# Kernel optimization log

Hardware: AMD Instinct MI355X
Metric: run time of the kernel (lower is better)

Reference implementation:

```python
"""One inference step of a 1-layer hybrid streaming encoder (parallel head groups, Hymba style).

Each layer is pre-RMSNorm. A single combined input projection produces, for the mixing width
D_MIX = D_MODEL, the q/k/v of a forgetting-attention head group (FoX, 16 heads), per-head
forget-gate logits, and the q/k/v of a stick-breaking-attention head group (16 heads). Each
group's output is RMS-normalised with its own gain, the groups are concatenated, and one output
projection writes back to the residual. It is followed by a pre-RMSNorm SwiGLU FFN, and a final
RMSNorm is applied at the end.

Inputs:
  x_prompt        (BATCH, SEQ, D_MODEL)        first frames of BATCH new streams (positions 0..SEQ-1)
  x_sample        (DEC_BATCH, DEC_SEQ, D_MODEL) next frames of DEC_BATCH running streams
  cache_fox_k     (DEPTH, DEC_BATCH, PAST_LEN, H_FOX, HEAD_DIM)
  cache_fox_v     (DEPTH, DEC_BATCH, PAST_LEN, H_FOX, HEAD_DIM)
  cache_fox_logf  (DEPTH, DEC_BATCH, PAST_LEN, H_FOX)   log forget value per cached row / head
  cache_sb_k      (DEPTH, DEC_BATCH, PAST_LEN, H_SB, HEAD_DIM)
  cache_sb_v      (DEPTH, DEC_BATCH, PAST_LEN, H_SB, HEAD_DIM)
  weights (stacked over DEPTH, except final_norm)

Returns the tuple
  (y_prompt        (BATCH, SEQ, D_MODEL),
   y_sample        (DEC_BATCH, DEC_SEQ, D_MODEL),
   new_p_fox_k     (DEPTH, BATCH, SEQ, H_FOX, HEAD_DIM),
   new_p_fox_v     (DEPTH, BATCH, SEQ, H_FOX, HEAD_DIM),
   new_p_fox_logf  (DEPTH, BATCH, SEQ, H_FOX),
   new_p_sb_k      (DEPTH, BATCH, SEQ, H_SB, HEAD_DIM),
   new_p_sb_v      (DEPTH, BATCH, SEQ, H_SB, HEAD_DIM),
   new_s_fox_k     (DEPTH, DEC_BATCH, DEC_SEQ, H_FOX, HEAD_DIM),
   new_s_fox_v     (DEPTH, DEC_BATCH, DEC_SEQ, H_FOX, HEAD_DIM),
   new_s_fox_logf  (DEPTH, DEC_BATCH, DEC_SEQ, H_FOX),
   new_s_sb_k      (DEPTH, DEC_BATCH, DEC_SEQ, H_SB, HEAD_DIM),
   new_s_sb_v      (DEPTH, DEC_BATCH, DEC_SEQ, H_SB, HEAD_DIM))
"""
import jax, jax.numpy as jnp
from jax import lax
import numpy as np

D_MODEL = 4096
BATCH = 8
SEQ = 2048
DEPTH = 1
DEC_BATCH = 16
DEC_SEQ = 32
PAST_LEN = 1024

Q_BLOCK = 128
HEAD_DIM = 128
N_HEADS = D_MODEL // HEAD_DIM
H_FOX = N_HEADS // 2
H_SB = N_HEADS - H_FOX
W_FOX = H_FOX * HEAD_DIM
W_SB = H_SB * HEAD_DIM
D_MIX = W_FOX + W_SB
D_IN = 3 * W_FOX + H_FOX + 3 * W_SB
D_FF = ((8 * D_MODEL // 3 + 255) // 256) * 256
EPS = 1e-6
NEG_INF = -1e30
FORGET_BIAS_INIT = 2.0


def _rmsnorm(x, g):
    x32 = x.astype(jnp.float32)
    y = x32 * lax.rsqrt(jnp.mean(x32 * x32, axis=-1, keepdims=True) + EPS)
    return (y * g.astype(jnp.float32)).astype(x.dtype)


def _project(h, w_in, b_forget):
    """Single combined input projection, columns partitioned among both head groups."""
    b, t = h.shape[:2]
    z = h @ w_in
    cuts = np.cumsum([W_FOX, W_FOX, W_FOX, H_FOX, W_SB, W_SB]).tolist()
    qf, kf, vf, fl, qs, ks, vs = jnp.split(z, cuts, axis=-1)
    r_fox = lambda a: a.reshape(b, t, H_FOX, HEAD_DIM)
    r_sb = lambda a: a.reshape(b, t, H_SB, HEAD_DIM)
    logf = jax.nn.log_sigmoid(fl.astype(jnp.float32) + b_forget.astype(jnp.float32))
    return r_fox(qf), r_fox(kf), r_fox(vf), logf, r_sb(qs), r_sb(ks), r_sb(vs)


def _fox_attend(q, k, v, cq, ck, qpos, kpos):
    """Forgetting attention. q (B,Tq,H,D); k,v (B,Tk,H,D); cq (B,Tq,H), ck (B,Tk,H) cumulative log-forget;
    logit[t,s] = q.k/sqrt(d) + (c_t - c_s) = q.k/sqrt(d) + sum_{s<j<=t} log f_j, causal s <= t."""
    s = jnp.einsum('bqhd,bkhd->bhqk', q, k).astype(jnp.float32) * (HEAD_DIM ** -0.5)
    cq32 = jnp.transpose(cq.astype(jnp.float32), (0, 2, 1))
    ck32 = jnp.transpose(ck.astype(jnp.float32), (0, 2, 1))
    s = s + (cq32[..., :, None] - ck32[..., None, :])
    mask = kpos[None, :] <= qpos[:, None]
    s = jnp.where(mask, s, NEG_INF)
    p = jax.nn.softmax(s, axis=-1)
    return jnp.einsum('bhqk,bkhd->bqhd', p.astype(v.dtype), v)


def _sb_attend(q, k, v, qpos, kpos):
    """Stick-breaking attention, strictly causal (s < t):
    A[t,s] = sigmoid(z_ts) * prod_{s<j<t} (1 - sigmoid(z_tj)), computed in log space."""
    z = jnp.einsum('bqhd,bkhd->bhqk', q, k).astype(jnp.float32) * (HEAD_DIM ** -0.5)
    mask = kpos[None, :] < qpos[:, None]
    log_1mb = jnp.where(mask, jax.nn.log_sigmoid(-z), 0.0)
    between = lax.cumsum(log_1mb, axis=3, reverse=True) - log_1mb
    a = jnp.where(mask, jnp.exp(jax.nn.log_sigmoid(z) + between), 0.0)
    return jnp.einsum('bhqk,bkhd->bqhd', a.astype(v.dtype), v)


def _to_blocks(a):
    """(B,T,...) -> (T//Q_BLOCK, B, Q_BLOCK, ...)"""
    b, t = a.shape[:2]
    a = a.reshape((b, t // Q_BLOCK, Q_BLOCK) + a.shape[2:])
    return jnp.moveaxis(a, 1, 0)


def _from_blocks(a):
    """(NB, B, Q_BLOCK, ...) -> (B, NB*Q_BLOCK, ...)"""
    a = jnp.moveaxis(a, 0, 1)
    return a.reshape((a.shape[0], a.shape[1] * a.shape[2]) + a.shape[3:])


def _merge_groups(o_fox, o_sb, g_fox, g_sb, w_out):
    """Per-group RMSNorm, concat over head groups, one output projection."""
    b, t = o_fox.shape[:2]
    a = _rmsnorm(o_fox.reshape(b, t, W_FOX), g_fox)
    s = _rmsnorm(o_sb.reshape(b, t, W_SB), g_sb)
    return jnp.concatenate([a, s], axis=-1) @ w_out


def _swiglu(h, w_gate, w_up, w_down):
    return (jax.nn.silu(h @ w_gate) * (h @ w_up)) @ w_down


def setup_inputs(seed: int = 0) -> dict:
    key = jax.random.key(seed)
    ks = jax.random.split(key, 20)
    f32 = jnp.float32
    nrm = lambda k, shape, scale: jax.random.normal(k, shape, f32) * scale
    cache_kv_fox = (DEPTH, DEC_BATCH, PAST_LEN, H_FOX, HEAD_DIM)
    cache_kv_sb = (DEPTH, DEC_BATCH, PAST_LEN, H_SB, HEAD_DIM)
    return {
        "x_prompt": nrm(ks[0], (BATCH, SEQ, D_MODEL), 1.0),
        "x_sample": nrm(ks[1], (DEC_BATCH, DEC_SEQ, D_MODEL), 1.0),
        "cache_fox_k": nrm(ks[2], cache_kv_fox, 1.0),
        "cache_fox_v": nrm(ks[3], cache_kv_fox, 1.0),
        "cache_fox_logf": jax.nn.log_sigmoid(FORGET_BIAS_INIT + nrm(ks[4], (DEPTH, DEC_BATCH, PAST_LEN, H_FOX), 1.0)),
        "cache_sb_k": nrm(ks[5], cache_kv_sb, 1.0),
        "cache_sb_v": nrm(ks[6], cache_kv_sb, 1.0),
        "attn_norm": 1.0 + nrm(ks[7], (DEPTH, D_MODEL), 0.01),
        "w_in": nrm(ks[8], (DEPTH, D_MODEL, D_IN), D_MODEL ** -0.5),
        "b_forget": FORGET_BIAS_INIT + nrm(ks[9], (DEPTH, H_FOX), 0.1),
        "out_norm_fox": 1.0 + nrm(ks[10], (DEPTH, W_FOX), 0.01),
        "out_norm_sb": 1.0 + nrm(ks[11], (DEPTH, W_SB), 0.01),
        "w_out": nrm(ks[12], (DEPTH, D_MIX, D_MODEL), D_MIX ** -0.5),
        "ffn_norm": 1.0 + nrm(ks[13], (DEPTH, D_MODEL), 0.01),
        "w_gate": nrm(ks[14], (DEPTH, D_MODEL, D_FF), D_MODEL ** -0.5),
        "w_up": nrm(ks[15], (DEPTH, D_MODEL, D_FF), D_MODEL ** -0.5),
        "w_down": nrm(ks[16], (DEPTH, D_FF, D_MODEL), D_FF ** -0.5),
        "final_norm": 1.0 + nrm(ks[17], (D_MODEL,), 0.01),
    }


def reference(x_prompt, x_sample, cache_fox_k, cache_fox_v, cache_fox_logf, cache_sb_k, cache_sb_v,
              attn_norm, w_in, b_forget, out_norm_fox, out_norm_sb, w_out,
              ffn_norm, w_gate, w_up, w_down, final_norm):
    xp, xs = x_prompt, x_sample
    t_p = xp.shape[1]
    t_s = xs.shape[1]
    past = cache_fox_k.shape[2]
    pos_p = jnp.arange(t_p, dtype=jnp.int32)
    pos_all = jnp.arange(past + t_s, dtype=jnp.int32)
    pos_q_s = past + jnp.arange(t_s, dtype=jnp.int32)

    p_fk, p_fv, p_fl, p_sk, p_sv = [], [], [], [], []
    s_fk, s_fv, s_fl, s_sk, s_sv = [], [], [], [], []
    for l in range(DEPTH):
        hp = _rmsnorm(xp, attn_norm[l])
        qf, kf, vf, lf, qsb, ksb, vsb = _project(hp, w_in[l], b_forget[l])
        cf = jnp.cumsum(lf, axis=1)
        o_fox = _from_blocks(lax.map(
            lambda blk: _fox_attend(blk[0], kf, vf, blk[1], cf, blk[2], pos_p),
            (_to_blocks(qf), _to_blocks(cf), pos_p.reshape(-1, Q_BLOCK))))
        o_sb = _from_blocks(lax.map(
            lambda blk: _sb_attend(blk[0], ksb, vsb, blk[1], pos_p),
            (_to_blocks(qsb), pos_p.reshape(-1, Q_BLOCK))))
        xp = xp + _merge_groups(o_fox, o_sb, out_norm_fox[l], out_norm_sb[l], w_out[l])
        xp = xp + _swiglu(_rmsnorm(xp, ffn_norm[l]), w_gate[l], w_up[l], w_down[l])
        p_fk.append(kf); p_fv.append(vf); p_fl.append(lf); p_sk.append(ksb); p_sv.append(vsb)

        hs = _rmsnorm(xs, attn_norm[l])
        qf2, kf2, vf2, lf2, qsb2, ksb2, vsb2 = _project(hs, w_in[l], b_forget[l])
        kf_all = jnp.concatenate([cache_fox_k[l], kf2], axis=1)
        vf_all = jnp.concatenate([cache_fox_v[l], vf2], axis=1)
        cf_all = jnp.cumsum(jnp.concatenate([cache_fox_logf[l].astype(jnp.float32), lf2], axis=1), axis=1)
        ksb_all = jnp.concatenate([cache_sb_k[l], ksb2], axis=1)
        vsb_all = jnp.concatenate([cache_sb_v[l], vsb2], axis=1)
        o_fox2 = _fox_attend(qf2, kf_all, vf_all, cf_all[:, past:], cf_all, pos_q_s, pos_all)
        o_sb2 = _sb_attend(qsb2, ksb_all, vsb_all, pos_q_s, pos_all)
        xs = xs + _merge_groups(o_fox2, o_sb2, out_norm_fox[l], out_norm_sb[l], w_out[l])
        xs = xs + _swiglu(_rmsnorm(xs, ffn_norm[l]), w_gate[l], w_up[l], w_down[l])
        s_fk.append(kf2); s_fv.append(vf2); s_fl.append(lf2); s_sk.append(ksb2); s_sv.append(vsb2)

    y_prompt = _rmsnorm(xp, final_norm)
    y_sample = _rmsnorm(xs, final_norm)
    return (y_prompt, y_sample,
            jnp.stack(p_fk), jnp.stack(p_fv), jnp.stack(p_fl), jnp.stack(p_sk), jnp.stack(p_sv),
            jnp.stack(s_fk), jnp.stack(s_fv), jnp.stack(s_fl), jnp.stack(s_sk), jnp.stack(s_sv))
```

## Files before the change

### kernel.hip

```cpp
#include <hip/hip_runtime.h>
#include <cstdio>
#include <cstdint>

#ifndef MK_N_LAUNCHES
#define MK_N_LAUNCHES 1
#endif

#define GAS __attribute__((address_space(1)))
#define LAS __attribute__((address_space(3)))
typedef unsigned short bf16;
typedef unsigned v4u __attribute__((ext_vector_type(4)));
typedef unsigned v2u __attribute__((ext_vector_type(2)));
typedef float f32x4 __attribute__((ext_vector_type(4)));
typedef float f32x16 __attribute__((ext_vector_type(16)));
typedef short bf16x8 __attribute__((ext_vector_type(8)));
typedef short s16x4 __attribute__((ext_vector_type(4)));
typedef GAS unsigned gu32;

constexpr int DM = 4096, NB = 8, SEQ = 2048, DB = 16, DS = 32, PAST = 1024, HD = 128, NHG = 16;
constexpr int WG = NHG * HD;
constexpr int DFF = 11008;
constexpr int MP = NB * SEQ, MS = DB * DS, MT = MP + MS;
constexpr int DIN = 3 * WG + NHG + 3 * WG;
constexpr int NIN = 6 * WG + 256;
// ... 220 lines not shown
#pragma unroll
            for (int ai = 0; ai < 2; ++ai)
#pragma unroll
                for (int m = 0; m < 4; ++m) { bf16_t* rowp = base + (size_t)(row0 + ai * HALF + m * 16) * DM;
#pragma unroll
                    for (int bj = 0; bj < 2; ++bj) { const f32x4 v0 = acc[ai][bj][m][0] * QSCALE, v1 = acc[ai][bj][m][1] * QSCALE;
                        v4u w; w.x = cvt_pk_bf16(v0[0], v0[1]); w.y = cvt_pk_bf16(v0[2], v0[3]); w.z = cvt_pk_bf16(v1[0], v1[1]); w.w = cvt_pk_bf16(v1[2], v1[3]);
                        *(v4u*)(rowp + bj * HALF) = w; } }
        } else {
            const int kvi = (seg == 1) ? 0 : (seg == 2) ? 1 : (seg == 4) ? 2 : 3;
            bf16_t* kvb = KV + (size_t)kvi * (KV_STRIDE / 2) + cseg;
            float* ob = out + (prompt ? O_PFK + (size_t)kvi * ((size_t)MP * WG) + (kvi >= 2 ? (size_t)MP * NHG : 0)
                                      : O_SFK + (size_t)kvi * ((size_t)MS * WG) + (kvi >= 2 ? (size_t)MS * NHG : 0)) + cseg;
#pragma unroll
            for (int ai = 0; ai < 2; ++ai)
#pragma unroll
                for (int m = 0; m < 4; ++m) { const int row = row0 + ai * HALF + m * 16; const int rs = row - MP;
                    const int kvrow = prompt ? row : MP + (rs >> 5) * TKS + PAST + (rs & 31);
                    const int orow = prompt ? row : rs;
                    bf16_t* rowp = kvb + (size_t)kvrow * WG; float* op = ob + (size_t)orow * WG;
#pragma unroll
                    for (int bj = 0; bj < 2; ++bj) { const f32x4 v0 = acc[ai][bj][m][0], v1 = acc[ai][bj][m][1];
                        v4u w; w.x = cvt_pk_bf16(v0[0], v0[1]); w.y = cvt_pk_bf16(v0[2], v0[3]); w.z = cvt_pk_bf16(v1[0], v1[1]); w.w = cvt_pk_bf16(v1[2], v1[3]);
                        *(v4u*)(rowp + bj * HALF) = w; if (!prompt) { *(f32x4*)(op + bj * HALF) = v0; *(f32x4*)(op + bj * HALF + 4) = v1; } } }
        }
    }
};
struct EpiX2 {
    static constexpr bool PERM = true;
    const float* rp; const float* rs; bf16_t* X2; float* ssq;
    __device__ __forceinline__ void operator()(const f32x4 (&acc)[2][2][4][2], const Unit& u, int wr, int wc, int fr, int fq) const {
        const int row0 = u.pm * BM + wr * 64 + fr, col0 = u.pn * BM + wc * 32 + 8 * fq;
        const bool prompt = u.pm < (MP / BM);
#pragma unroll
        for (int ai = 0; ai < 2; ++ai)
#pragma unroll
            for (int m = 0; m < 4; ++m) { const int row = row0 + ai * HALF + m * 16;
                const float* rr = (prompt ? rp + (size_t)row * DM : rs + (size_t)(row - MP) * DM) + col0; bf16_t* op = X2 + (size_t)row * DM + col0;
                f32x4 rv[2][2];
#pragma unroll
                for (int bj = 0; bj < 2; ++bj)
#pragma unroll
                    for (int n = 0; n < 2; ++n) rv[bj][n] = *(const f32x4*)(rr + bj * HALF + n * 4);
                float s = 0.f;
#pragma unroll
                for (int bj = 0; bj < 2; ++bj) { const f32x4 v0 = acc[ai][bj][m][0] + rv[bj][0], v1 = acc[ai][bj][m][1] + rv[bj][1];
                    s += (v0[0] * v0[0] + v0[1] * v0[1]) + (v0[2] * v0[2] + v0[3] * v0[3]) + (v1[0] * v1[0] + v1[1] * v1[1]) + (v1[2] * v1[2] + v1[3] * v1[3]);
// ... 35 lines not shown
struct EpiGlu {
    static constexpr bool PERM = true;
    bf16_t* ACT; const float* ssq;
    __device__ __forceinline__ void operator()(const f32x4 (&acc)[2][2][4][2], const Unit& u, int wr, int wc, int fr, int fq) const {
        const int row0 = u.pm * BM + wr * 64 + fr, col0 = u.pn * HALF + wc * 32 + 8 * fq;
#pragma unroll
        for (int ai = 0; ai < 2; ++ai)
#pragma unroll
            for (int m = 0; m < 4; ++m) { const int row = row0 + ai * HALF + m * 16; bf16_t* rowp = ACT + (size_t)row * DFF + col0; float r[8];
                const float rstd = rsqrtf(ssq[row] * (1.f / DM) + EPS);
#pragma unroll
                for (int n = 0; n < 2; ++n)
#pragma unroll
                    for (int j = 0; j < 4; ++j) { const float g = acc[ai][0][m][n][j] * rstd, up = acc[ai][1][m][n][j] * rstd;
                        r[n * 4 + j] = g * __builtin_amdgcn_rcpf(1.0f + __builtin_amdgcn_exp2f(-g * LOG2E)) * up; }
                v4u w; w.x = cvt_pk_bf16(r[0], r[1]); w.y = cvt_pk_bf16(r[2], r[3]); w.z = cvt_pk_bf16(r[4], r[5]); w.w = cvt_pk_bf16(r[6], r[7]);
                *(v4u*)rowp = w; }
    }
};
}

namespace att {
constexpr int SHM_V = 16384, SHM_K = 16384;
constexpr int OFF_V = 0, OFF_K = 2 * SHM_V, OFF_WS = 4 * 16384, OFF_U = OFF_WS + NWAVES * 256, OFF_SCAN = OFF_U + (2048 + 64) * 4, ATT_LDS = OFF_SCAN + 64;
static_assert(ATT_LDS <= RING_BYTES, "attention LDS");
#define KSWZ(row, colB) ((row) * 256 + ((colB) ^ (((row) & 7) << 4)))
#define SBAR() __builtin_amdgcn_sched_barrier(0)
__device__ __forceinline__ int slot32(int k) { return (k & 3) | (((k >> 2) & 3) << 3) | (((k >> 4) & 1) << 2); }
__device__ __forceinline__ int v_st(int k, int c) { const int kk = (k & ~0xC) | ((k & 4) << 1) | ((k & 8) >> 1); return ((kk >> 3) * 4 + (c >> 5)) * 512 + ((kk & 7) * 32 + (c & 31)) * 2; }
__device__ __forceinline__ int v_rd_base(int lane) { return ((lane & 3) << 3) | (((lane >> 2) & 3) << 6) | (((lane >> 4) & 1) << 5) | (((lane >> 5) & 1) << 8); }
constexpr int v_rd_off(int d0, int ks, int half) { return d0 * 512 + ks * 4096 + half * 2048; }
__device__ __forceinline__ int crow(int r, int hi) { return (r & 3) + 8 * (r >> 2) + 4 * hi; }
__device__ __forceinline__ float partner(float x, int hi) { auto rr = __builtin_amdgcn_permlane32_swap(__float_as_uint(x), __float_as_uint(x), false, false); return __uint_as_float(hi ? rr[0] : rr[1]); }

__device__ __forceinline__ void qkt(f32x16& p0, f32x16& p1, LAS const unsigned char* Kt, int r32, int hi, const bf16x8* qr) {
    p0 = f32x16{}; p1 = f32x16{};
    LAS const unsigned char* kb[4];
#pragma unroll
    for (int dd = 0; dd < 4; ++dd) kb[dd] = Kt + KSWZ(r32, (dd * 16 + hi * 8) * 2);
#pragma unroll
    for (int d0 = 0; d0 < 8; ++d0) { LAS const unsigned char* a = kb[d0 & 3] + (d0 >> 2) * 128;
        const bf16x8 b0 = *(LAS const bf16x8*)a;
        const bf16x8 b1 = *(LAS const bf16x8*)(a + 32 * 256);
        p0 = __builtin_amdgcn_mfma_f32_32x32x16_bf16(b0, qr[d0], p0, 0, 0, 0);
        p1 = __builtin_amdgcn_mfma_f32_32x32x16_bf16(b1, qr[d0], p1, 0, 0, 0); }
}
__device__ __forceinline__ void pv_tile(f32x16* o, int vb0, bf16x8 pa0, bf16x8 pa1, bf16x8 pa2, bf16x8 pa3) {
#define TRRD(dst, off) asm volatile("ds_read_b64_tr_b16 %0, %1 offset:%2" : "=&v"(dst) : "v"(vb0), "i"(off) : "memory")
#define PV_D0(d0) do { s16x4 l0, l1, l2, l3, h0, h1, h2, h3; constexpr int b_ = v_rd_off(d0, 0, 0); \
        TRRD(l0, b_); TRRD(h0, b_ + 2048); TRRD(l1, b_ + 4096); TRRD(h1, b_ + 6144); TRRD(l2, b_ + 8192); TRRD(h2, b_ + 10240); TRRD(l3, b_ + 12288); TRRD(h3, b_ + 14336); \
        asm volatile("s_waitcnt lgkmcnt(0)" ::: "memory"); SBAR(); \
        o[d0] = __builtin_amdgcn_mfma_f32_32x32x16_bf16(pa0, (bf16x8){l0[0], l0[1], l0[2], l0[3], h0[0], h0[1], h0[2], h0[3]}, o[d0], 0, 0, 0); \
        o[d0] = __builtin_amdgcn_mfma_f32_32x32x16_bf16(pa1, (bf16x8){l1[0], l1[1], l1[2], l1[3], h1[0], h1[1], h1[2], h1[3]}, o[d0], 0, 0, 0); \
        o[d0] = __builtin_amdgcn_mfma_f32_32x32x16_bf16(pa2, (bf16x8){l2[0], l2[1], l2[2], l2[3], h2[0], h2[1], h2[2], h2[3]}, o[d0], 0, 0, 0); \
        o[d0] = __builtin_amdgcn_mfma_f32_32x32x16_bf16(pa3, (bf16x8){l3[0], l3[1], l3[2], l3[3], h3[0], h3[1], h3[2], h3[3]}, o[d0], 0, 0, 0); } while (0)
    PV_D0(0); PV_D0(1); PV_D0(2); PV_D0(3);
#undef PV_D0
#undef TRRD
}
#define PK4(P, B_, OUT) do { unsigned a0 = cvt_pk_bf16(P[B_+0], P[B_+1]), a1 = cvt_pk_bf16(P[B_+2], P[B_+3]); \
        unsigned b0 = cvt_pk_bf16(P[B_+4], P[B_+5]), b1 = cvt_pk_bf16(P[B_+6], P[B_+7]); \
        auto r0 = __builtin_amdgcn_permlane32_swap(a0, b0, false, false); auto r1 = __builtin_amdgcn_permlane32_swap(a1, b1, false, false); \
        v4u w = {r0[0], r1[0], r0[1], r1[1]}; OUT = __builtin_bit_cast(bf16x8, w); } while (0)

template <class F> __device__ __forceinline__ void scan_u(LAS float* U, LAS float* scan, int n, F lf) {
    const int tid = threadIdx.x, lane = tid & 63, wid = tid >> 6, t0 = 4 * tid;
    float v0 = t0 < n ? lf(t0) : 0.f, v1 = t0 + 1 < n ? lf(t0 + 1) : 0.f, v2 = t0 + 2 < n ? lf(t0 + 2) : 0.f, v3 = t0 + 3 < n ? lf(t0 + 3) : 0.f;
    v1 += v0; v2 += v1; v3 += v2;
    float x = v3;
#pragma unroll
    for (int o = 1; o < 64; o <<= 1) { const float y = __shfl_up(x, o); if (lane >= o) x += y; }
    if (lane == 63) scan[wid] = x;
    __syncthreads();
    float pre = x - v3;
    for (int w = 0; w < wid; ++w) pre += scan[w];
    f32x4 r = {-(v0 + pre) * LOG2E, -(v1 + pre) * LOG2E, -(v2 + pre) * LOG2E, -(v3 + pre) * LOG2E};
    *(LAS f32x4*)(U + t0) = r;
    __syncthreads();
}

__device__ __forceinline__ int islot(int rho) { return (rho & 0x23) | (((rho >> 3) & 3) << 2) | (((rho >> 2) & 1) << 4); }
template <int MODE>
__device__ __forceinline__ void attn_unit(LAS unsigned char* lds, const bf16* Q, const bf16* K, const bf16* V, bf16* O, int P0, int Tk, int nact) {
    const int tid = threadIdx.x, wid = __builtin_amdgcn_readfirstlane(tid >> 6), lane = tid & 63, r32 = lane & 31, hi = lane >> 5;
    const bool active = wid < nact;
    const int nrows = 32 * nact;
    const int NT = (P0 + nrows + 63) >> 6;
    LAS unsigned char* V_lds = lds + OFF_V; LAS unsigned char* K_lds = lds + OFF_K;
    LAS float* wsf = (LAS float*)(lds + OFF_WS) + wid * 64; LAS float* li_l = wsf; LAS float* al_l = wsf + 32;
    LAS const float* U = (LAS const float*)(lds + OFF_U);
    int kkey[2], kcol[2], vkey[2], vcol[2];
#pragma unroll
    for (int i = 0; i < 2; ++i) {
        const int q = wid * 2 + i;
        { const int rho = q * 4 + (lane >> 4), cpos = lane & 15; kkey[i] = islot(rho); kcol[i] = (cpos ^ (rho & 7)) * 8; }
        { const int sub = q * 2 + (lane >> 5), kk = (sub >> 2) * 8 + ((lane & 31) >> 2), ks = (kk & ~0xC) | ((kk & 4) << 1) | ((kk & 8) >> 1); vkey[i] = islot(ks); vcol[i] = (sub & 3) * 32 + (lane & 3) * 8; }
    }
    const int vb0 = (int)(size_t)V_lds + v_rd_base(lane);
    const int qlo = P0 + wid * 32, tq = qlo + r32;
    bf16x8 qr[8];
    if (active) {
#pragma unroll
        for (int d0 = 0; d0 < 8; ++d0) qr[d0] = *(const bf16x8*)(Q + (size_t)(wid * 32 + r32) * DM + d0 * 16 + hi * 8);
    } else {
#pragma unroll
        for (int d0 = 0; d0 < 8; ++d0) qr[d0] = bf16x8{};
    }
#define TILE_OF(t) (NT - 1 - (t))
#define STAGE(j, bf) do { _Pragma("unroll") for (int _i = 0; _i < 2; ++_i) { \
        int kk_ = (j) * 64 + kkey[_i]; kk_ = kk_ < Tk ? kk_ : Tk - 1; int vk_ = (j) * 64 + vkey[_i]; vk_ = vk_ < Tk ? vk_ : Tk - 1; \
        __builtin_amdgcn_global_load_lds((const unsigned*)(K + (size_t)kk_ * WG + kcol[_i]), (LAS unsigned*)(K_lds + (bf) * SHM_K + (wid * 2 + _i) * 1024), 16, 0, 0); \
        __builtin_amdgcn_global_load_lds((const unsigned*)(V + (size_t)vk_ * WG + vcol[_i]), (LAS unsigned*)(V_lds + (bf) * SHM_V + (wid * 2 + _i) * 1024), 16, 0, 0); } } while (0)
    STAGE(TILE_OF(0), 0); VM_WAIT();
    __syncthreads();
    float m_reg = -1e30f, l_reg = 0.f, carry = 0.f;
    f32x16 o[4] = {};
    for (int t = 0; t < NT; ++t) {
        const int j = TILE_OF(t), kb = j * 64, bufo = (t & 1) * SHM_K;
        if (t + 1 < NT) STAGE(TILE_OF(t + 1), (t + 1) & 1);
        if (active && kb <= qlo + 31) {
            f32x16 p0, p1;
            qkt(p0, p1, K_lds + bufo, r32, hi, qr);
            bf16x8 pa0, pa1, pa2, pa3;
            const int dq = tq - kb - 16 * hi;
            const bool need_mask = kb + 63 >= qlo;
            if (MODE == 0) {
                LAS const f32x4* up0 = (LAS const f32x4*)(U + kb + 16 * hi); LAS const f32x4* up1 = (LAS const f32x4*)(U + kb + 32 + 16 * hi);
#pragma unroll
                for (int g = 0; g < 4; ++g) { const f32x4 a = up0[g], b = up1[g];
#pragma unroll
                    for (int jj = 0; jj < 4; ++jj) { p0[4 * g + jj] += a[jj]; p1[4 * g + jj] += b[jj]; } }
                if (need_mask) { const float NEG = -__builtin_inff();
#pragma unroll
                    for (int r = 0; r < 16; ++r) { if (r > dq) p0[r] = NEG; if (r + 32 > dq) p1[r] = NEG; } }
                float pmax = p0[0];
#pragma unroll
                for (int r = 1; r < 16; ++r) pmax = fmaxf(pmax, p0[r]);
#pragma unroll
                for (int r = 0; r < 16; ++r) pmax = fmaxf(pmax, p1[r]);
                pmax = fmaxf(pmax, partner(pmax, hi));
                const float mn = fmaxf(m_reg, pmax);
                const bool grew = __any(mn > m_reg);
                float ps = 0.f;
#pragma unroll
                for (int r = 0; r < 16; ++r) { p0[r] = __builtin_amdgcn_exp2f(p0[r] - mn); p1[r] = __builtin_amdgcn_exp2f(p1[r] - mn); ps += p0[r] + p1[r]; }
                ps += partner(ps, hi);
                if (grew) {
                    const float alpha = __builtin_amdgcn_exp2f(m_reg - mn);
                    l_reg = l_reg * alpha + ps;
                    if (hi == 0) al_l[r32] = alpha;
                    LDS_WAIT();
#pragma unroll
                    for (int g = 0; g < 4; ++g) { const f32x4 a = *(LAS const f32x4*)(al_l + 8 * g + 4 * hi);
#pragma unroll
                        for (int jj = 0; jj < 4; ++jj)
#pragma unroll
                            for (int d_ = 0; d_ < 4; ++d_) o[d_][4 * g + jj] *= a[jj]; }
                } else l_reg += ps;
                m_reg = mn;
            } else {
                f32x16 l1;
#pragma unroll
                for (int r = 0; r < 16; ++r) l1[r] = -(fmaxf(p1[r], 0.f) + __builtin_amdgcn_logf(1.0f + __builtin_amdgcn_exp2f(-fabsf(p1[r]))));
                if (need_mask) {
#pragma unroll
                    for (int r = 0; r < 16; ++r) if (r + 32 >= dq) l1[r] = 0.f; }
#pragma unroll
                for (int r = 14; r >= 0; --r) l1[r] += l1[r + 1];
                const float T1 = l1[0], oT1 = partner(T1, hi);
                const float off1 = carry + (hi ? 0.f : oT1);
#pragma unroll
                for (int r = 0; r < 16; ++r) p1[r] = __builtin_amdgcn_exp2f(p1[r] + l1[r] + off1);
                if (need_mask) {
#pragma unroll
                    for (int r = 0; r < 16; ++r) if (r + 32 >= dq) p1[r] = 0.f; }
                f32x16 l0;
#pragma unroll
                for (int r = 0; r < 16; ++r) l0[r] = -(fmaxf(p0[r], 0.f) + __builtin_amdgcn_logf(1.0f + __builtin_amdgcn_exp2f(-fabsf(p0[r]))));
                if (need_mask) {
#pragma unroll
                    for (int r = 0; r < 16; ++r) if (r >= dq) l0[r] = 0.f; }
#pragma unroll
                for (int r = 14; r >= 0; --r) l0[r] += l0[r + 1];
                const float T0 = l0[0], oT0 = partner(T0, hi);
                const float off0 = carry + T1 + oT1 + (hi ? 0.f : oT0);
                carry += (T0 + oT0) + (T1 + oT1);
#pragma unroll
                for (int r = 0; r < 16; ++r) p0[r] = __builtin_amdgcn_exp2f(p0[r] + l0[r] + off0);
                if (need_mask) {
#pragma unroll
                    for (int r = 0; r < 16; ++r) if (r >= dq) p0[r] = 0.f; }
            }
            PK4(p0, 0, pa0); PK4(p0, 8, pa1); PK4(p1, 0, pa2); PK4(p1, 8, pa3);
            pv_tile(o, vb0 + bufo, pa0, pa1, pa2, pa3);
        }
        VM_WAIT();
        __syncthreads();
    }
    if (active) {
        if (MODE == 0) {
            if (hi == 0) li_l[r32] = 1.0f / l_reg;
            LDS_WAIT();
#pragma unroll
            for (int g = 0; g < 4; ++g) { const f32x4 a = *(LAS const f32x4*)(li_l + 8 * g + 4 * hi);
#pragma unroll
                for (int jj = 0; jj < 4; ++jj)
#pragma unroll
                    for (int d_ = 0; d_ < 4; ++d_) o[d_][4 * g + jj] *= a[jj]; }
        }
        bf16* Ow = O + (size_t)(wid * 32) * DM;
#pragma unroll
        for (int r = 0; r < 16; ++r) { const int orow = crow(r, hi);
#pragma unroll
            for (int d0 = 0; d0 < 4; ++d0) { const float v = o[d0][r]; const float vn = __shfl_xor(v, 1);
                if ((r32 & 1) == 0) *(unsigned*)(Ow + (size_t)orow * DM + d0 * 32 + r32) = cvt_pk_bf16(v, vn); } }
    }
    __syncthreads();
#undef TILE_OF
#undef STAGE
}
#undef PK4
}

#define XB_TMO      128
#define XB_XCNT(j)  (256  + 64 * (j))
#define XB_XSUB(j)  (1280 + 64 * (j))
#define XB_XGEN(j)  (2304 + 64 * (j))
#define XB_TOP      3328
#define XB_TOPGEN   3392
#define XCD_BAR_WORDS 3456
#define XB_SPIN_CAP (1u << 18)
__device__ __forceinline__ unsigned xb_ld(unsigned* p)              { return __hip_atomic_load(p, __ATOMIC_RELAXED, __HIP_MEMORY_SCOPE_AGENT); }
__device__ __forceinline__ unsigned xb_add(unsigned* p, unsigned v) { return __hip_atomic_fetch_add(p, v, __ATOMIC_RELAXED, __HIP_MEMORY_SCOPE_AGENT); }
__device__ __forceinline__ unsigned xb_xcc_id() { return (unsigned)__builtin_amdgcn_s_getreg((3 << 11) | 20) & 0xFu; }
#define XB_SPIN(cond, bar) do { unsigned _sp = 0; while (cond) { __builtin_amdgcn_s_sleep(1); \
    if ((++_sp & 255u) == 0u) { if (xb_ld(&(bar)[XB_TMO])) break; if (_sp > XB_SPIN_CAP) { atomicAdd(&(bar)[XB_TMO], 1u); break; } } } } while (0)
struct XcdBarrier { unsigned* bar; unsigned x; volatile LAS unsigned* st; };
__device__ __forceinline__ XcdBarrier xcd_barrier_post(unsigned* bar, volatile LAS unsigned* st) {
    XcdBarrier b; b.bar = bar; b.x = xb_xcc_id(); b.st = st;
    if (threadIdx.x == 0) (void)xb_add(&bar[XB_XCNT(b.x)], 1u);
    return b;
}
// ... 118 lines not shown
            else if ((r_ -= I_OUT) < I_G) { const int kb = r_ / 344, nb = r_ % 344; W_ = w_gate; ldw_ = DFF; WT_ = Wgu_t; ksc_ = g_ffn; k0_ = 64 * kb; n0_ = 32 * nb; dr_ = (n0_ >> 7) * 256 + (n0_ & 127); } \
            else if ((r_ -= I_G) < I_U) { const int kb = r_ / 344, nb = r_ % 344; W_ = w_up; ldw_ = DFF; WT_ = Wgu_t; ksc_ = g_ffn; k0_ = 64 * kb; n0_ = 32 * nb; dr_ = (n0_ >> 7) * 256 + 128 + (n0_ & 127); } \
            else { r_ -= I_U; const int kb = r_ / 128, nb = r_ % 128; W_ = w_down; ldw_ = DM; K_ = DFF; WT_ = Wdn_t; k0_ = 64 * kb; n0_ = 32 * nb; dr_ = 32 * nb; } } while (0)
        if (gw < NITEMS) {
            const float* W; const float* ksc; bf16* WT; int ldw, K, k0, n0, nc, dr;
            f32x4 ra[8], rb[8];
            int it = gw;
            TR_DECODE(it, W, ksc, WT, ldw, K, k0, n0, nc, dr);
            tr_load(ra, W, ldw, k0, n0, lane);
            for (;;) {
                const int itn = it + NGW; const bool more = itn < NITEMS;
                const float* W2 = W; const float* ksc2 = ksc; bf16* WT2 = WT; int ldw2 = ldw, K2 = K, k02 = k0, n02 = n0, nc2 = nc, dr2 = dr;
                if (more) { TR_DECODE(itn, W2, ksc2, WT2, ldw2, K2, k02, n02, nc2, dr2); tr_load(rb, W2, ldw2, k02, n02, lane); }
                tr_proc(ra, ksc, K, k0, nc, WT, dr, scr, lane);
                if (!more) break;
#pragma unroll
                for (int j = 0; j < 8; ++j) ra[j] = rb[j];
                W = W2; ksc = ksc2; WT = WT2; ldw = ldw2; K = K2; k0 = k02; n0 = n02; nc = nc2; dr = dr2; it = itn;
            }
        }
#undef TR_DECODE
        for (int i = gw * 64 + lane; i < 240 * DM / 8; i += NGW * 64) *(v4u*)(Win_t + (size_t)(6 * WG + 16) * DM + (size_t)i * 8) = (v4u){0u, 0u, 0u, 0u};
        for (int m = gw; m < MT; m += NGW) rms_row_bf16(m < MP ? x_prompt + (size_t)m * DM : x_sample + (size_t)(m - MP) * DM, g_attn, XN + (size_t)m * DM, lane);
        for (int it = gw; it < 4 * DB * PAST; it += NGW) { const int kvi = it / (DB * PAST), rr = it % (DB * PAST), b = rr / PAST, t = rr % PAST;
            const float* src = (kvi == 0 ? cache_fk : kvi == 1 ? cache_fv : kvi == 2 ? cache_sk : cache_sv) + (size_t)rr * WG;
            bf16* dst = KVB + (size_t)kvi * (KV_STRIDE / 2) + (size_t)(MP + b * TKS + t) * WG;
#pragma unroll
            for (int j = 0; j < 8; ++j) { const f32x4 v = ((const f32x4*)src)[lane + 64 * j]; v2u w; w.x = cvt_pk_bf16(v.x, v.y); w.y = cvt_pk_bf16(v.z, v.w); ((v2u*)dst)[lane + 64 * j] = w; } }
        if (BOTH(0)) GRID_BAR();
    }

    if (IN(1)) {
        pg8::Gemm g{XN, Win_t, MT, NIN, DM}; pg8::StaticOrder S; S.init(MT, NIN, DM, G, bx);
        pg8::EpiIn E{QO, KVB, out, b_forget};
        pg8::gemm_phase<pg8::EpiIn, pg8::StaticOrder, true, true>(lds + RING_OFF, g, S, E);
        if (BOTH(1)) GRID_BAR();
    }

    if (IN(2)) {
        LAS float* U = (LAS float*)(lds + att::OFF_U); LAS float* scn = (LAS float*)(lds + att::OFF_SCAN);
        constexpr int N_ITEMS = 512 + 512 + 256 + 256;
        for (int it = vcu; it < N_ITEMS; it += G) {
            if (it < 1024) {
                const int mode = it >> 9, r = it & 511, bh = r >> 2, pi = r & 3, b = bh >> 4, h = bh & 15;
                const bf16* Kp = KVB + (size_t)(mode * 2) * (KV_STRIDE / 2) + (size_t)(b * SEQ) * WG + h * HD;
                const bf16* Vp = Kp + (KV_STRIDE / 2);
                bf16* Qp = QO + (size_t)(b * SEQ) * DM + mode * WG + h * HD;
                if (mode == 0) {
                    const float* lf = out + O_PFL + (size_t)(b * SEQ) * NHG + h;
                    att::scan_u(U, scn, SEQ, [&](int t) { return lf[(size_t)t * NHG]; });
                }
#pragma unroll 1
                for (int pass = 0; pass < 2; ++pass) { const int qb = pass ? 7 - pi : pi; bf16* Qb = Qp + (size_t)(qb * 256) * DM;
#ifndef NO_FOX
                    if (mode == 0) att::attn_unit<0>(lds + RING_OFF, Qb, Kp, Vp, Qb, qb * 256, SEQ, 8);
#endif
#ifndef NO_SB
                    if (mode == 1) att::attn_unit<1>(lds + RING_OFF, Qb, Kp, Vp, Qb, qb * 256, SEQ, 8);
#endif
 }
            } else {
                const int r = it - 1024, mode = r >> 8, bh = r & 255, b = bh >> 4, h = bh & 15;
                const bf16* Kp = KVB + (size_t)(mode * 2) * (KV_STRIDE / 2) + (size_t)(MP + b * TKS) * WG + h * HD;
                const bf16* Vp = Kp + (KV_STRIDE / 2);
                bf16* Qb = QO + (size_t)(MP + b * DS) * DM + mode * WG + h * HD;
                if (mode == 0) {
                    const float* lfc = cache_fl + (size_t)(b * PAST) * NHG + h; const float* lfn = out + O_SFL + (size_t)(b * DS) * NHG + h;
                    att::scan_u(U, scn, TKS, [&](int t) { return t < PAST ? lfc[(size_t)t * NHG] : lfn[(size_t)(t - PAST) * NHG]; });
#ifndef NO_FOX
                    att::attn_unit<0>(lds + RING_OFF, Qb, Kp, Vp, Qb, PAST, TKS, 1);
#endif
                } else {
#ifndef NO_SB
                    att::attn_unit<1>(lds + RING_OFF, Qb, Kp, Vp, Qb, PAST, TKS, 1);
#endif
                }
            }
        }
        if (BOTH(2)) GRID_BAR();
    }

    if (IN(3)) {
        for (int m = gw; m < MT; m += NGW) { v4u* row = (v4u*)(QO + (size_t)m * DM) + lane;
            v4u v[8]; float sf = 0.f, ss = 0.f;
#pragma unroll
            for (int j = 0; j < 8; ++j) { v[j] = row[64 * j]; float s = 0.f;
#pragma unroll
                for (int e = 0; e < 4; ++e) { const float a = bf_lo(v[j][e]), b = bf_hi(v[j][e]); s += a * a + b * b; }
                if (j < 4) sf += s; else ss += s; }
            const float rf = rsqrtf(wave_sum(sf) * (1.f / WG) + EPS), rs = rsqrtf(wave_sum(ss) * (1.f / WG) + EPS);
#pragma unroll
            for (int j = 0; j < 8; ++j) { const float rr = j < 4 ? rf : rs; const float* gp = (j < 4 ? g_of : g_os) + (lane + 64 * (j & 3)) * 8;
                const f32x4 g0 = *(const f32x4*)gp, g1 = *(const f32x4*)(gp + 4); v4u w;
                w.x = cvt_pk_bf16(bf_lo(v[j].x) * rr * g0.x, bf_hi(v[j].x) * rr * g0.y); w.y = cvt_pk_bf16(bf_lo(v[j].y) * rr * g0.z, bf_hi(v[j].y) * rr * g0.w);
                w.z = cvt_pk_bf16(bf_lo(v[j].z) * rr * g1.x, bf_hi(v[j].z) * rr * g1.y); w.w = cvt_pk_bf16(bf_lo(v[j].w) * rr * g1.z, bf_hi(v[j].w) * rr * g1.w);
                row[64 * j] = w; } }
        { constexpr size_t CH_PER = (size_t)MP * WG / 8, NCH = 4 * CH_PER;
          for (size_t g0 = (size_t)gw * 256 + lane; g0 < NCH; g0 += (size_t)NGW * 256) { const int kvi = (int)(g0 / CH_PER); const size_t rem = g0 % CH_PER;
              const bf16* sp = KVB + (size_t)kvi * (KV_STRIDE / 2) + rem * 8;
              float* dst = out + O_PFK + (size_t)kvi * ((size_t)MP * WG) + (kvi >= 2 ? (size_t)MP * NHG : 0) + rem * 8;
              v4u x[4];
#pragma unroll
              for (int e = 0; e < 4; ++e) x[e] = *(const v4u*)(sp + (size_t)e * 512);
#pragma unroll
              for (int e = 0; e < 4; ++e) { *(f32x4*)(dst + (size_t)e * 512) = (f32x4){bf_lo(x[e].x), bf_hi(x[e].x), bf_lo(x[e].y), bf_hi(x[e].y)};
                  *(f32x4*)(dst + (size_t)e * 512 + 4) = (f32x4){bf_lo(x[e].z), bf_hi(x[e].z), bf_lo(x[e].w), bf_hi(x[e].w)}; } } }
        if (BOTH(3)) GRID_BAR();
    }

    float* SSQ = (float*)(ctl + CW_SSQ);
    if (IN(4)) {
        pg8::Gemm g{QO, Wout_t, MT, DM, DM}; pg8::StaticOrder S; S.init(MT, DM, DM, G, bx);
        pg8::EpiX2 E{x_prompt, x_sample, XN, SSQ};
        pg8::gemm_phase<pg8::EpiX2, pg8::StaticOrder, true, true>(lds + RING_OFF, g, S, E);
        if (BOTH(4)) GRID_BAR();
    }

    if (IN(6)) {
#ifndef PROBE_REP6
#define PROBE_REP6 1
#endif
#pragma unroll 1
        for (int rep = 0; rep < PROBE_REP6; ++rep) {
        pg8::Gemm g{XN, Wgu_t, MT, 2 * DFF, DM}; pg8::StaticOrder S; S.init(MT, 2 * DFF, DM, G, bx);
        pg8::EpiGlu E{ACT, SSQ};
        pg8::gemm_phase<pg8::EpiGlu, pg8::StaticOrder, true, true>(lds + RING_OFF, g, S, E);
        if (BOTH(6)) GRID_BAR();
        }
    }
// ... 59 lines not shown
```

Baseline: 7.116 ms.

## Stage decode KV straight from fp32 caches, write prompt KV fp32 in epilogue, add stick-breaking early exit

The decode attention no longer reads a bf16 copy of the past caches. Seven producer waves load the fp32 cache and new-row outputs directly, convert them to bf16 and stage them into LDS, while one wave computes. The separate cache-conversion pass in phase 0 and the bf16-to-fp32 prompt KV copy in phase 3 are removed, because the projection epilogue now writes fp32 KV output for the prompt rows as well. Stick-breaking attention is rewritten from log-space cumulative sums into multiplicative sigmoid products, with a shared LDS flag that lets all waves stop once every wave's carry reaches zero. FoX now seeds the QK accumulator with the U bias instead of adding it afterwards. These changes touch several phases and alter the numerics, since products can underflow where log sums would not.

New measurement: 6.784 ms. 1.05x faster.

```diff
diff --git a/kernel.hip b/kernel.hip
--- a/kernel.hip
+++ b/kernel.hip
@@ -266,7 +266,8 @@
 #pragma unroll
                     for (int bj = 0; bj < 2; ++bj) { const f32x4 v0 = acc[ai][bj][m][0], v1 = acc[ai][bj][m][1];
                         v4u w; w.x = cvt_pk_bf16(v0[0], v0[1]); w.y = cvt_pk_bf16(v0[2], v0[3]); w.z = cvt_pk_bf16(v1[0], v1[1]); w.w = cvt_pk_bf16(v1[2], v1[3]);
-                        *(v4u*)(rowp + bj * HALF) = w; if (!prompt) { *(f32x4*)(op + bj * HALF) = v0; *(f32x4*)(op + bj * HALF + 4) = v1; } } }
+                        if (prompt) *(v4u*)(rowp + bj * HALF) = w;
+                        *(f32x4*)(op + bj * HALF) = v0; *(f32x4*)(op + bj * HALF + 4) = v1; } }
         }
     }
 };
@@ -348,7 +349,7 @@
 
 namespace att {
 constexpr int SHM_V = 16384, SHM_K = 16384;
-constexpr int OFF_V = 0, OFF_K = 2 * SHM_V, OFF_WS = 4 * 16384, OFF_U = OFF_WS + NWAVES * 256, OFF_SCAN = OFF_U + (2048 + 64) * 4, ATT_LDS = OFF_SCAN + 64;
+constexpr int OFF_V = 0, OFF_K = 2 * SHM_V, OFF_WS = 4 * 16384, OFF_U = OFF_WS + NWAVES * 256, OFF_SCAN = OFF_U + (2048 + 64) * 4, OFF_FLAG = OFF_SCAN + 64, ATT_LDS = OFF_FLAG + 64;
 static_assert(ATT_LDS <= RING_BYTES, "attention LDS");
 #define KSWZ(row, colB) ((row) * 256 + ((colB) ^ (((row) & 7) << 4)))
 #define SBAR() __builtin_amdgcn_sched_barrier(0)
@@ -360,7 +361,6 @@
 __device__ __forceinline__ float partner(float x, int hi) { auto rr = __builtin_amdgcn_permlane32_swap(__float_as_uint(x), __float_as_uint(x), false, false); return __uint_as_float(hi ? rr[0] : rr[1]); }
 
 __device__ __forceinline__ void qkt(f32x16& p0, f32x16& p1, LAS const unsigned char* Kt, int r32, int hi, const bf16x8* qr) {
-    p0 = f32x16{}; p1 = f32x16{};
     LAS const unsigned char* kb[4];
 #pragma unroll
     for (int dd = 0; dd < 4; ++dd) kb[dd] = Kt + KSWZ(r32, (dd * 16 + hi * 8) * 2);
@@ -406,15 +406,17 @@
 }
 
 __device__ __forceinline__ int islot(int rho) { return (rho & 0x23) | (((rho >> 3) & 3) << 2) | (((rho >> 2) & 1) << 4); }
-template <int MODE>
-__device__ __forceinline__ void attn_unit(LAS unsigned char* lds, const bf16* Q, const bf16* K, const bf16* V, bf16* O, int P0, int Tk, int nact) {
-    const int tid = threadIdx.x, wid = __builtin_amdgcn_readfirstlane(tid >> 6), lane = tid & 63, r32 = lane & 31, hi = lane >> 5;
+template <int MODE, bool SAMPLE>
+__device__ __forceinline__ void attn_unit(LAS unsigned char* lds, const bf16* Q, const bf16* K, const bf16* V, bf16* O, int P0, const float* Kc, const float* Vc, const float* Kn, const float* Vn) {
+    int tid_ = threadIdx.x; asm volatile("" : "+v"(tid_));
+    const int tid = tid_, wid = __builtin_amdgcn_readfirstlane(tid >> 6), lane = tid & 63, r32 = lane & 31, hi = lane >> 5;
+    constexpr int nact = SAMPLE ? 1 : NWAVES, Tk = SAMPLE ? TKS : SEQ;
     const bool active = wid < nact;
-    const int nrows = 32 * nact;
-    const int NT = (P0 + nrows + 63) >> 6;
+    const int NT = (P0 + 32 * nact + 63) >> 6;
     LAS unsigned char* V_lds = lds + OFF_V; LAS unsigned char* K_lds = lds + OFF_K;
     LAS float* wsf = (LAS float*)(lds + OFF_WS) + wid * 64; LAS float* li_l = wsf; LAS float* al_l = wsf + 32;
     LAS const float* U = (LAS const float*)(lds + OFF_U);
+    LAS unsigned* flg = (LAS unsigned*)(lds + OFF_FLAG);
     int kkey[2], kcol[2], vkey[2], vcol[2];
 #pragma unroll
     for (int i = 0; i < 2; ++i) {
@@ -422,40 +424,61 @@
         { const int rho = q * 4 + (lane >> 4), cpos = lane & 15; kkey[i] = islot(rho); kcol[i] = (cpos ^ (rho & 7)) * 8; }
         { const int sub = q * 2 + (lane >> 5), kk = (sub >> 2) * 8 + ((lane & 31) >> 2), ks = (kk & ~0xC) | ((kk & 4) << 1) | ((kk & 8) >> 1); vkey[i] = islot(ks); vcol[i] = (sub & 3) * 32 + (lane & 3) * 8; }
     }
+    if (MODE == 1 && lane == 0) { flg[wid] = active ? 0u : 1u; flg[8 + wid] = active ? 0u : 1u; }
+#define TILE_OF(t) (NT - 1 - (t))
+#define STAGE_DMA(j, bf) do { _Pragma("unroll") for (int _i = 0; _i < 2; ++_i) { \
+        int kk_ = (j) * 64 + kkey[_i]; kk_ = kk_ < Tk ? kk_ : Tk - 1; int vk_ = (j) * 64 + vkey[_i]; vk_ = vk_ < Tk ? vk_ : Tk - 1; \
+        __builtin_amdgcn_global_load_lds((const unsigned*)(K + (size_t)kk_ * WG + kcol[_i]), (LAS unsigned*)(K_lds + (bf) * SHM_K + (wid * 2 + _i) * 1024), 16, 0, 0); \
+        __builtin_amdgcn_global_load_lds((const unsigned*)(V + (size_t)vk_ * WG + vcol[_i]), (LAS unsigned*)(V_lds + (bf) * SHM_V + (wid * 2 + _i) * 1024), 16, 0, 0); } } while (0)
+#define STAGE_F32(j, bf) do { const int lt_ = tid - 64; f32x4 fa_[5], fb_[5]; int dst_[5]; \
+        _Pragma("unroll") for (int jj_ = 0; jj_ < 5; ++jj_) { const int i_ = lt_ + 448 * jj_; int key_, col_; const bool isv_ = i_ >= 1024; \
+            if (!isv_) { const int rho = i_ >> 4, cpos = i_ & 15; key_ = islot(rho); col_ = (cpos ^ (rho & 7)) * 8; dst_[jj_] = OFF_K + (bf) * SHM_K + i_ * 16; } \
+            else { const int iv = i_ - 1024, sub = iv >> 5, kk = (sub >> 2) * 8 + ((iv & 31) >> 2), ks = (kk & ~0xC) | ((kk & 4) << 1) | ((kk & 8) >> 1); key_ = islot(ks); col_ = (sub & 3) * 32 + (iv & 3) * 8; dst_[jj_] = OFF_V + (bf) * SHM_V + iv * 16; } \
+            int ka_ = (j) * 64 + key_; ka_ = ka_ < Tk ? ka_ : Tk - 1; \
+            const float* src_ = (ka_ < PAST ? (isv_ ? Vc : Kc) + (size_t)ka_ * WG : (isv_ ? Vn : Kn) + (size_t)(ka_ - PAST) * WG) + col_; \
+            if (i_ < 2048) { fa_[jj_] = *(const f32x4*)src_; fb_[jj_] = *(const f32x4*)(src_ + 4); } } \
+        _Pragma("unroll") for (int jj_ = 0; jj_ < 5; ++jj_) { const int i_ = lt_ + 448 * jj_; \
+            if (i_ < 2048) { v4u w_; w_.x = cvt_pk_bf16(fa_[jj_].x, fa_[jj_].y); w_.y = cvt_pk_bf16(fa_[jj_].z, fa_[jj_].w); w_.z = cvt_pk_bf16(fb_[jj_].x, fb_[jj_].y); w_.w = cvt_pk_bf16(fb_[jj_].z, fb_[jj_].w); \
+                *(LAS v4u*)(lds + dst_[jj_]) = w_; } } } while (0)
+    if (SAMPLE && wid >= 1) {
+        STAGE_F32(TILE_OF(0), 0); LDS_WAIT();
+        __syncthreads();
+        for (int t = 0; t < NT; ++t) {
+            if (t + 1 < NT) STAGE_F32(TILE_OF(t + 1), (t + 1) & 1);
+            LDS_WAIT();
+            __syncthreads();
+            if (MODE == 1) { const v4u fa = *(LAS const v4u*)(flg + (t & 1) * 8), fb = *(LAS const v4u*)(flg + (t & 1) * 8 + 4);
+                if ((fa.x & fa.y & fa.z & fa.w & fb.x & fb.y & fb.z & fb.w) != 0u) break; }
+        }
+        __syncthreads();
+        return;
+    }
     const int vb0 = (int)(size_t)V_lds + v_rd_base(lane);
     const int qlo = P0 + wid * 32, tq = qlo + r32;
     bf16x8 qr[8];
-    if (active) {
-#pragma unroll
-        for (int d0 = 0; d0 < 8; ++d0) qr[d0] = *(const bf16x8*)(Q + (size_t)(wid * 32 + r32) * DM + d0 * 16 + hi * 8);
-    } else {
-#pragma unroll
-        for (int d0 = 0; d0 < 8; ++d0) qr[d0] = bf16x8{};
-    }
-#define TILE_OF(t) (NT - 1 - (t))
-#define STAGE(j, bf) do { _Pragma("unroll") for (int _i = 0; _i < 2; ++_i) { \
-        int kk_ = (j) * 64 + kkey[_i]; kk_ = kk_ < Tk ? kk_ : Tk - 1; int vk_ = (j) * 64 + vkey[_i]; vk_ = vk_ < Tk ? vk_ : Tk - 1; \
-        __builtin_amdgcn_global_load_lds((const unsigned*)(K + (size_t)kk_ * WG + kcol[_i]), (LAS unsigned*)(K_lds + (bf) * SHM_K + (wid * 2 + _i) * 1024), 16, 0, 0); \
-        __builtin_amdgcn_global_load_lds((const unsigned*)(V + (size_t)vk_ * WG + vcol[_i]), (LAS unsigned*)(V_lds + (bf) * SHM_V + (wid * 2 + _i) * 1024), 16, 0, 0); } } while (0)
-    STAGE(TILE_OF(0), 0); VM_WAIT();
+#pragma unroll
+    for (int d0 = 0; d0 < 8; ++d0) qr[d0] = *(const bf16x8*)(Q + (size_t)(wid * 32 + r32) * DM + d0 * 16 + hi * 8);
+    if (!SAMPLE) { STAGE_DMA(TILE_OF(0), 0); VM_WAIT(); }
     __syncthreads();
-    float m_reg = -1e30f, l_reg = 0.f, carry = 0.f;
+    float m_reg = -1e30f, l_reg = 0.f, carry = 1.f;
     f32x16 o[4] = {};
     for (int t = 0; t < NT; ++t) {
         const int j = TILE_OF(t), kb = j * 64, bufo = (t & 1) * SHM_K;
-        if (t + 1 < NT) STAGE(TILE_OF(t + 1), (t + 1) & 1);
-        if (active && kb <= qlo + 31) {
+        if (!SAMPLE && t + 1 < NT) STAGE_DMA(TILE_OF(t + 1), (t + 1) & 1);
+        if (kb <= qlo + 31) {
             f32x16 p0, p1;
+            if (MODE == 0) {
+                LAS const f32x4* up0 = (LAS const f32x4*)(U + kb + 16 * hi); LAS const f32x4* up1 = (LAS const f32x4*)(U + kb + 32 + 16 * hi);
+#pragma unroll
+                for (int g = 0; g < 4; ++g) { const f32x4 a = up0[g], b = up1[g];
+#pragma unroll
+                    for (int jj = 0; jj < 4; ++jj) { p0[4 * g + jj] = a[jj]; p1[4 * g + jj] = b[jj]; } }
+            } else { p0 = f32x16{}; p1 = f32x16{}; }
             qkt(p0, p1, K_lds + bufo, r32, hi, qr);
             bf16x8 pa0, pa1, pa2, pa3;
             const int dq = tq - kb - 16 * hi;
             const bool need_mask = kb + 63 >= qlo;
             if (MODE == 0) {
-                LAS const f32x4* up0 = (LAS const f32x4*)(U + kb + 16 * hi); LAS const f32x4* up1 = (LAS const f32x4*)(U + kb + 32 + 16 * hi);
-#pragma unroll
-                for (int g = 0; g < 4; ++g) { const f32x4 a = up0[g], b = up1[g];
-#pragma unroll
-                    for (int jj = 0; jj < 4; ++jj) { p0[4 * g + jj] += a[jj]; p1[4 * g + jj] += b[jj]; } }
                 if (need_mask) { const float NEG = -__builtin_inff();
 #pragma unroll
                     for (int r = 0; r < 16; ++r) { if (r > dq) p0[r] = NEG; if (r + 32 > dq) p1[r] = NEG; } }
@@ -485,45 +508,45 @@
                 } else l_reg += ps;
                 m_reg = mn;
             } else {
-                f32x16 l1;
-#pragma unroll
-                for (int r = 0; r < 16; ++r) l1[r] = -(fmaxf(p1[r], 0.f) + __builtin_amdgcn_logf(1.0f + __builtin_amdgcn_exp2f(-fabsf(p1[r]))));
+                f32x16 w1;
+#pragma unroll
+                for (int r = 0; r < 16; ++r) { p1[r] = __builtin_amdgcn_exp2f(fminf(p1[r], 80.f)); w1[r] = __builtin_amdgcn_rcpf(1.0f + p1[r]); }
                 if (need_mask) {
 #pragma unroll
-                    for (int r = 0; r < 16; ++r) if (r + 32 >= dq) l1[r] = 0.f; }
-#pragma unroll
-                for (int r = 14; r >= 0; --r) l1[r] += l1[r + 1];
-                const float T1 = l1[0], oT1 = partner(T1, hi);
-                const float off1 = carry + (hi ? 0.f : oT1);
-#pragma unroll
-                for (int r = 0; r < 16; ++r) p1[r] = __builtin_amdgcn_exp2f(p1[r] + l1[r] + off1);
+                    for (int r = 0; r < 16; ++r) if (r + 32 >= dq) { p1[r] = 0.f; w1[r] = 1.f; } }
+#pragma unroll
+                for (int r = 14; r >= 0; --r) w1[r] *= w1[r + 1];
+                const float T1 = w1[0], oT1 = partner(T1, hi);
+                const float f1 = hi ? carry : carry * oT1;
+#pragma unroll
+                for (int r = 0; r < 16; ++r) p1[r] = p1[r] * (w1[r] * f1);
+                f32x16 w0;
+#pragma unroll
+                for (int r = 0; r < 16; ++r) { p0[r] = __builtin_amdgcn_exp2f(fminf(p0[r], 80.f)); w0[r] = __builtin_amdgcn_rcpf(1.0f + p0[r]); }
                 if (need_mask) {
 #pragma unroll
-                    for (int r = 0; r < 16; ++r) if (r + 32 >= dq) p1[r] = 0.f; }
-                f32x16 l0;
-#pragma unroll
-                for (int r = 0; r < 16; ++r) l0[r] = -(fmaxf(p0[r], 0.f) + __builtin_amdgcn_logf(1.0f + __builtin_amdgcn_exp2f(-fabsf(p0[r]))));
-                if (need_mask) {
-#pragma unroll
-                    for (int r = 0; r < 16; ++r) if (r >= dq) l0[r] = 0.f; }
-#pragma unroll
-                for (int r = 14; r >= 0; --r) l0[r] += l0[r + 1];
-                const float T0 = l0[0], oT0 = partner(T0, hi);
-                const float off0 = carry + T1 + oT1 + (hi ? 0.f : oT0);
-                carry += (T0 + oT0) + (T1 + oT1);
-#pragma unroll
-                for (int r = 0; r < 16; ++r) p0[r] = __builtin_amdgcn_exp2f(p0[r] + l0[r] + off0);
-                if (need_mask) {
-#pragma unroll
-                    for (int r = 0; r < 16; ++r) if (r >= dq) p0[r] = 0.f; }
+                    for (int r = 0; r < 16; ++r) if (r >= dq) { p0[r] = 0.f; w0[r] = 1.f; } }
+#pragma unroll
+                for (int r = 14; r >= 0; --r) w0[r] *= w0[r + 1];
+                const float T0 = w0[0], oT0 = partner(T0, hi);
+                const float f0 = (carry * (T1 * oT1)) * (hi ? 1.f : oT0);
+#pragma unroll
+                for (int r = 0; r < 16; ++r) p0[r] = p0[r] * (w0[r] * f0);
+                carry = carry * ((T0 * oT0) * (T1 * oT1));
             }
             PK4(p0, 0, pa0); PK4(p0, 8, pa1); PK4(p1, 0, pa2); PK4(p1, 8, pa3);
             pv_tile(o, vb0 + bufo, pa0, pa1, pa2, pa3);
         }
-        VM_WAIT();
+        if (MODE == 1) { const bool dead = __all(carry == 0.f) != 0; if (lane == 0) flg[(t & 1) * 8 + wid] = dead ? 1u : 0u; }
+        if (!SAMPLE) VM_WAIT();
+        LDS_WAIT();
         __syncthreads();
-    }
-    if (active) {
+        if (MODE == 1) {
+            const v4u fa = *(LAS const v4u*)(flg + (t & 1) * 8), fb = *(LAS const v4u*)(flg + (t & 1) * 8 + 4);
+            if ((fa.x & fa.y & fa.z & fa.w & fb.x & fb.y & fb.z & fb.w) != 0u) break;
+        }
+    }
+    {
         if (MODE == 0) {
             if (hi == 0) li_l[r32] = 1.0f / l_reg;
             LDS_WAIT();
@@ -543,7 +566,8 @@
     }
     __syncthreads();
 #undef TILE_OF
-#undef STAGE
+#undef STAGE_DMA
+#undef STAGE_F32
 }
 #undef PK4
 }
@@ -708,11 +732,6 @@
 #undef TR_DECODE
         for (int i = gw * 64 + lane; i < 240 * DM / 8; i += NGW * 64) *(v4u*)(Win_t + (size_t)(6 * WG + 16) * DM + (size_t)i * 8) = (v4u){0u, 0u, 0u, 0u};
         for (int m = gw; m < MT; m += NGW) rms_row_bf16(m < MP ? x_prompt + (size_t)m * DM : x_sample + (size_t)(m - MP) * DM, g_attn, XN + (size_t)m * DM, lane);
-        for (int it = gw; it < 4 * DB * PAST; it += NGW) { const int kvi = it / (DB * PAST), rr = it % (DB * PAST), b = rr / PAST, t = rr % PAST;
-            const float* src = (kvi == 0 ? cache_fk : kvi == 1 ? cache_fv : kvi == 2 ? cache_sk : cache_sv) + (size_t)rr * WG;
-            bf16* dst = KVB + (size_t)kvi * (KV_STRIDE / 2) + (size_t)(MP + b * TKS + t) * WG;
-#pragma unroll
-            for (int j = 0; j < 8; ++j) { const f32x4 v = ((const f32x4*)src)[lane + 64 * j]; v2u w; w.x = cvt_pk_bf16(v.x, v.y); w.y = cvt_pk_bf16(v.z, v.w); ((v2u*)dst)[lane + 64 * j] = w; } }
         if (BOTH(0)) GRID_BAR();
     }
 
@@ -738,27 +757,27 @@
                 }
 #pragma unroll 1
                 for (int pass = 0; pass < 2; ++pass) { const int qb = pass ? 7 - pi : pi; bf16* Qb = Qp + (size_t)(qb * 256) * DM;
-#ifndef NO_FOX
-                    if (mode == 0) att::attn_unit<0>(lds + RING_OFF, Qb, Kp, Vp, Qb, qb * 256, SEQ, 8);
+#ifndef NO_A0
+                    if (mode == 0) att::attn_unit<0, false>(lds + RING_OFF, Qb, Kp, Vp, Qb, qb * 256, nullptr, nullptr, nullptr, nullptr);
 #endif
-#ifndef NO_SB
-                    if (mode == 1) att::attn_unit<1>(lds + RING_OFF, Qb, Kp, Vp, Qb, qb * 256, SEQ, 8);
+#ifndef NO_A1
+                    if (mode == 1) att::attn_unit<1, false>(lds + RING_OFF, Qb, Kp, Vp, Qb, qb * 256, nullptr, nullptr, nullptr, nullptr);
 #endif
- }
+                }
             } else {
                 const int r = it - 1024, mode = r >> 8, bh = r & 255, b = bh >> 4, h = bh & 15;
-                const bf16* Kp = KVB + (size_t)(mode * 2) * (KV_STRIDE / 2) + (size_t)(MP + b * TKS) * WG + h * HD;
-                const bf16* Vp = Kp + (KV_STRIDE / 2);
                 bf16* Qb = QO + (size_t)(MP + b * DS) * DM + mode * WG + h * HD;
+                const float* Kc = (mode ? cache_sk : cache_fk) + (size_t)(b * PAST) * WG + h * HD; const float* Vc = (mode ? cache_sv : cache_fv) + (size_t)(b * PAST) * WG + h * HD;
+                const float* Kn = out + (mode ? O_SSK : O_SFK) + (size_t)(b * DS) * WG + h * HD; const float* Vn = out + (mode ? O_SSV : O_SFV) + (size_t)(b * DS) * WG + h * HD;
                 if (mode == 0) {
                     const float* lfc = cache_fl + (size_t)(b * PAST) * NHG + h; const float* lfn = out + O_SFL + (size_t)(b * DS) * NHG + h;
                     att::scan_u(U, scn, TKS, [&](int t) { return t < PAST ? lfc[(size_t)t * NHG] : lfn[(size_t)(t - PAST) * NHG]; });
-#ifndef NO_FOX
-                    att::attn_unit<0>(lds + RING_OFF, Qb, Kp, Vp, Qb, PAST, TKS, 1);
+#ifndef NO_A2
+                    att::attn_unit<0, true>(lds + RING_OFF, Qb, nullptr, nullptr, Qb, PAST, Kc, Vc, Kn, Vn);
 #endif
                 } else {
-#ifndef NO_SB
-                    att::attn_unit<1>(lds + RING_OFF, Qb, Kp, Vp, Qb, PAST, TKS, 1);
+#ifndef NO_A3
+                    att::attn_unit<1, true>(lds + RING_OFF, Qb, nullptr, nullptr, Qb, PAST, Kc, Vc, Kn, Vn);
 #endif
                 }
             }
@@ -781,16 +800,6 @@
                 w.x = cvt_pk_bf16(bf_lo(v[j].x) * rr * g0.x, bf_hi(v[j].x) * rr * g0.y); w.y = cvt_pk_bf16(bf_lo(v[j].y) * rr * g0.z, bf_hi(v[j].y) * rr * g0.w);
                 w.z = cvt_pk_bf16(bf_lo(v[j].z) * rr * g1.x, bf_hi(v[j].z) * rr * g1.y); w.w = cvt_pk_bf16(bf_lo(v[j].w) * rr * g1.z, bf_hi(v[j].w) * rr * g1.w);
                 row[64 * j] = w; } }
-        { constexpr size_t CH_PER = (size_t)MP * WG / 8, NCH = 4 * CH_PER;
-          for (size_t g0 = (size_t)gw * 256 + lane; g0 < NCH; g0 += (size_t)NGW * 256) { const int kvi = (int)(g0 / CH_PER); const size_t rem = g0 % CH_PER;
-              const bf16* sp = KVB + (size_t)kvi * (KV_STRIDE / 2) + rem * 8;
-              float* dst = out + O_PFK + (size_t)kvi * ((size_t)MP * WG) + (kvi >= 2 ? (size_t)MP * NHG : 0) + rem * 8;
-              v4u x[4];
-#pragma unroll
-              for (int e = 0; e < 4; ++e) x[e] = *(const v4u*)(sp + (size_t)e * 512);
-#pragma unroll
-              for (int e = 0; e < 4; ++e) { *(f32x4*)(dst + (size_t)e * 512) = (f32x4){bf_lo(x[e].x), bf_hi(x[e].x), bf_lo(x[e].y), bf_hi(x[e].y)};
-                  *(f32x4*)(dst + (size_t)e * 512 + 4) = (f32x4){bf_lo(x[e].z), bf_hi(x[e].z), bf_lo(x[e].w), bf_hi(x[e].w)}; } } }
         if (BOTH(3)) GRID_BAR();
     }
 
```
